# Optimization experiments

Hardware: AMD Instinct MI355X
Metric: run time of the kernel (lower is better)

The kernel has to match this reference:

```python
import math
import jax, jax.numpy as jnp
from jax import lax
import numpy as np

D_MODEL = 2048
BATCH = 4
SEQ = 2048
DEPTH = 4

N_MIXERS = 4
MIX_WIDTH = D_MODEL
GROUP_W = MIX_WIDTH // N_MIXERS
S5_CH_PER_GROUP = 16
S5_GROUPS = GROUP_W // S5_CH_PER_GROUP
S5_STATE = 64
S5_DT_MIN = 0.001
S5_DT_MAX = 0.1
POOL_WINDOWS = (2, 4, 8, 16)
POOL_CH = GROUP_W // len(POOL_WINDOWS)
CONV_WIDTH = 31
ATT_HEADS = 8
ATT_HEAD_DIM = GROUP_W // ATT_HEADS
DILATED_PATTERNS = ((128, 1), (512, 4), (2048, 16))
ATT_BLOCK = 128
REL_BUCKETS = 32
REL_MAX_DIST = 2048
MEM_LEN = 256
X_HEADS = 4
X_HEAD_DIM = 128
X_WIDTH = X_HEADS * X_HEAD_DIM
D_FF = 4 * D_MODEL
NORM_EPS = 1e-6
NEG_INF = -1e30
IN_WIDTH = GROUP_W + GROUP_W + 2 * GROUP_W + 3 * GROUP_W


F32 = jnp.float32


def rmsnorm(x, g):
    xf = x.astype(F32)
    y = xf * lax.rsqrt(jnp.mean(xf * xf, axis=-1, keepdims=True) + NORM_EPS)
    return (y * g.astype(F32)).astype(x.dtype)


def layernorm(x, g, b):
    xf = x.astype(F32)
    xc = xf - jnp.mean(xf, axis=-1, keepdims=True)
    y = xc * lax.rsqrt(jnp.mean(xc * xc, axis=-1, keepdims=True) + NORM_EPS)
    return (y * g.astype(F32) + b.astype(F32)).astype(x.dtype)


def group_rmsnorm(y, g, out_dtype):
    Bsz, L, _ = y.shape
    yf = y.astype(F32).reshape(Bsz, L, N_MIXERS, GROUP_W)
    yf = yf * lax.rsqrt(jnp.mean(yf * yf, axis=-1, keepdims=True) + NORM_EPS)
    return (yf.reshape(Bsz, L, MIX_WIDTH) * g.astype(F32)).astype(out_dtype)


def _cmul(ar, ai, br, bi):
    return ar * br - ai * bi, ar * bi + ai * br


def s5_mixer(u, lam_re, lam_im, log_dt, b_re, b_im, c_re, c_im, d_skip, w_glu):
    Bsz, L, _ = u.shape
    uf = u.astype(F32).reshape(Bsz, L, S5_GROUPS, S5_CH_PER_GROUP)
    lr = lam_re.astype(F32)
    li = lam_im.astype(F32)
    dt = jnp.exp(log_dt.astype(F32))[:, None]
    mag = jnp.exp(lr * dt)
    ab_r, ab_i = mag * jnp.cos(li * dt), mag * jnp.sin(li * dt)
    den = lr * lr + li * li
    nr, ni = ab_r - 1.0, ab_i
    f_r = (nr * lr + ni * li) / den
    f_i = (ni * lr - nr * li) / den
    bb_r, bb_i = _cmul(f_r[..., None], f_i[..., None], b_re.astype(F32), b_im.astype(F32))
    bu_r = jnp.einsum('gnc,blgc->blgn', bb_r, uf)
    bu_i = jnp.einsum('gnc,blgc->blgn', bb_i, uf)
    a_r = jnp.broadcast_to(ab_r, bu_r.shape)
    a_i = jnp.broadcast_to(ab_i, bu_i.shape)

    def combine(e1, e2):
        a1r, a1i, b1r, b1i = e1
        a2r, a2i, b2r, b2i = e2
        ar, ai = _cmul(a2r, a2i, a1r, a1i)
        br, bi = _cmul(a2r, a2i, b1r, b1i)
        return ar, ai, br + b2r, bi + b2i

    _, _, xr, xi = lax.associative_scan(combine, (a_r, a_i, bu_r, bu_i), axis=1)
    y = jnp.einsum('gcn,blgn->blgc', c_re.astype(F32), xr) - jnp.einsum('gcn,blgn->blgc', c_im.astype(F32), xi)
    y = y.reshape(Bsz, L, GROUP_W) + d_skip.astype(F32) * uf.reshape(Bsz, L, GROUP_W)
    g = jax.nn.gelu(y)
    out = g * jax.nn.sigmoid(jnp.einsum('blc,cd->bld', g, w_glu.astype(F32)))
    return out.astype(u.dtype)


def pool_mixer(u, pool_w, pool_scale):
    Bsz, L, _ = u.shape
    uf = u.astype(F32).reshape(Bsz, L, len(POOL_WINDOWS), POOL_CH)
    cs = jnp.cumsum(uf, axis=1)
    t = jnp.arange(L)
    pooled = []
    for gi, w in enumerate(POOL_WINDOWS):
        c = cs[:, :, gi]
        shifted = jnp.pad(c, ((0, 0), (w, 0), (0, 0)))[:, :L]
        cnt = jnp.minimum(t + 1, w).astype(F32)[None, :, None]
        pooled.append((c - shifted) / cnt - uf[:, :, gi])
    p = jnp.stack(pooled, axis=2)
    y = jnp.einsum('blgc,gcd->blgd', p, pool_w.astype(F32)).reshape(Bsz, L, GROUP_W)
    return (y * pool_scale.astype(F32)).astype(u.dtype)


def conv_mixer(u, w_dw, b_dw, ln_g, ln_b, w_pw):
    val, gate = jnp.split(u, 2, axis=-1)
    h = val * jax.nn.sigmoid(gate)
    h = lax.conv_general_dilated(h, w_dw[:, None, :], window_strides=(1,),
                                 padding=((CONV_WIDTH - 1, 0),),
                                 dimension_numbers=('NWC', 'WIO', 'NWC'),
                                 feature_group_count=GROUP_W) + b_dw
    h = jax.nn.silu(layernorm(h, ln_g, ln_b))
    return jnp.einsum('blc,cd->bld', h, w_pw)


def _t5_bucket(dist):
    n = np.maximum(dist, 0)
    max_exact = REL_BUCKETS // 2
    large = max_exact + (np.log(np.maximum(n, 1) / max_exact) / np.log(REL_MAX_DIST / max_exact)
                         * (REL_BUCKETS - max_exact)).astype(np.int64)
    large = np.minimum(large, REL_BUCKETS - 1)
    return np.where(n < max_exact, n, large).astype(np.int32)


def _dilated_branch(q, k, v, rel_bias, window, dilation):
    Bsz, L, H, E = q.shape
    Ls = L // dilation
    nb = -(-Ls // ATT_BLOCK)
    pad = nb * ATT_BLOCK - Ls

    def to_sub(t):
        t = t.reshape(Bsz, Ls, dilation, H, E).transpose(0, 2, 3, 1, 4)
        return jnp.pad(t, ((0, 0), (0, 0), (0, 0), (0, pad), (0, 0)))

    def band(t):
        t = jnp.pad(t, ((0, 0), (0, 0), (0, 0), (ATT_BLOCK, 0), (0, 0)))
        t = t.reshape(Bsz, dilation, H, nb + 1, ATT_BLOCK, E)
        return jnp.concatenate([t[:, :, :, :-1], t[:, :, :, 1:]], axis=4)

    qb = to_sub(q).reshape(Bsz, dilation, H, nb, ATT_BLOCK, E)
    kb = band(to_sub(k))
    vb = band(to_sub(v))
    s = jnp.einsum('bdhnqe,bdhnke->bdhnqk', qb, kb, preferred_element_type=F32) * (E ** -0.5)
    a_idx = np.arange(ATT_BLOCK)[:, None]
    b_idx = np.arange(2 * ATT_BLOCK)[None, :]
    sub_dist = a_idx + ATT_BLOCK - b_idx
    key_idx = np.arange(nb)[:, None, None] * ATT_BLOCK - ATT_BLOCK + b_idx[None]
    valid = (sub_dist >= 0) & (sub_dist <= window // dilation) & (key_idx >= 0)
    bucket = _t5_bucket(sub_dist * dilation)
    bias = jnp.transpose(rel_bias[jnp.asarray(bucket)], (2, 0, 1)).astype(F32)
    s = s + bias[None, None, :, None]
    s = jnp.where(jnp.asarray(valid)[None, None, None], s, NEG_INF)
    m = jnp.max(s, axis=-1, keepdims=True)
    p = jnp.exp(s - m)
    den = jnp.sum(p, axis=-1, keepdims=True)
    o = jnp.einsum('bdhnqk,bdhnke->bdhnqe', p, vb.astype(F32)) / den
    lse = (m + jnp.log(den))[..., 0]
    o = o.reshape(Bsz, dilation, H, nb * ATT_BLOCK, E)[:, :, :, :Ls]
    o = o.transpose(0, 3, 1, 2, 4).reshape(Bsz, L, H, E)
    lse = lse.reshape(Bsz, dilation, H, nb * ATT_BLOCK)[:, :, :, :Ls]
    lse = lse.transpose(0, 3, 1, 2).reshape(Bsz, L, H)
    return o, lse


def dilated_attention(qkv, rel_bias):
    Bsz, L, _ = qkv.shape
    q, k, v = [t.reshape(Bsz, L, ATT_HEADS, ATT_HEAD_DIM) for t in jnp.split(qkv, 3, axis=-1)]
    outs, lses = [], []
    for window, dilation in DILATED_PATTERNS:
        o, lse = _dilated_branch(q, k, v, rel_bias, window, dilation)
        outs.append(o)
        lses.append(lse)
    wts = jax.nn.softmax(jnp.stack(lses, axis=0), axis=0)
    o = jnp.einsum('pblh,pblhe->blhe', wts, jnp.stack(outs, axis=0))
    return o.reshape(Bsz, L, GROUP_W).astype(qkv.dtype)


def cross_attention(h, mem_n, w_xq, w_xk, w_xv, w_xo):
    Bsz, L, _ = h.shape
    M = mem_n.shape[1]
    q = jnp.einsum('bld,de->ble', h, w_xq).reshape(Bsz, L, X_HEADS, X_HEAD_DIM)
    k = jnp.einsum('bmd,de->bme', mem_n, w_xk).reshape(Bsz, M, X_HEADS, X_HEAD_DIM)
    v = jnp.einsum('bmd,de->bme', mem_n, w_xv).reshape(Bsz, M, X_HEADS, X_HEAD_DIM)
    s = jnp.einsum('blhe,bmhe->bhlm', q, k, preferred_element_type=F32) * (X_HEAD_DIM ** -0.5)
    p = jax.nn.softmax(s, axis=-1)
    o = jnp.einsum('bhlm,bmhe->blhe', p, v.astype(F32)).reshape(Bsz, L, X_WIDTH).astype(h.dtype)
    return jnp.einsum('ble,ed->bld', o, w_xo)


def setup_inputs(seed: int = 0) -> dict:
    key = jax.random.key(seed)
    ks = iter(jax.random.split(key, 48))

    def nrm(shape, scale):
        return jax.random.normal(next(ks), shape, F32) * scale

    def gain(shape):
        return 1.0 + nrm(shape, 0.02)

    x = nrm((BATCH, SEQ, D_MODEL), 1.0)
    mem = nrm((BATCH, MEM_LEN, D_MODEL), 1.0)
    rel_bias = nrm((REL_BUCKETS, ATT_HEADS), 0.2)
    mem_norm_g = gain((D_MODEL,))
    norm_mix_g = gain((DEPTH, D_MODEL))
    w_in = nrm((DEPTH, D_MODEL, IN_WIDTH), D_MODEL ** -0.5)
    s5_lam_re = -0.5 * jnp.exp(nrm((DEPTH, S5_GROUPS, S5_STATE), 0.02))
    s5_lam_im = math.pi * jnp.arange(S5_STATE, dtype=F32) + nrm((DEPTH, S5_GROUPS, S5_STATE), 0.02)
    s5_log_dt = jax.random.uniform(next(ks), (DEPTH, S5_GROUPS), F32,
                                   math.log(S5_DT_MIN), math.log(S5_DT_MAX))
    s5_b_re = nrm((DEPTH, S5_GROUPS, S5_STATE, S5_CH_PER_GROUP), (2 * S5_CH_PER_GROUP) ** -0.5)
    s5_b_im = nrm((DEPTH, S5_GROUPS, S5_STATE, S5_CH_PER_GROUP), (2 * S5_CH_PER_GROUP) ** -0.5)
    s5_c_re = nrm((DEPTH, S5_GROUPS, S5_CH_PER_GROUP, S5_STATE), 0.5)
    s5_c_im = nrm((DEPTH, S5_GROUPS, S5_CH_PER_GROUP, S5_STATE), 0.5)
    s5_d = nrm((DEPTH, GROUP_W), 1.0)
    s5_w_glu = nrm((DEPTH, GROUP_W, GROUP_W), GROUP_W ** -0.5)
    pool_w = nrm((DEPTH, len(POOL_WINDOWS), POOL_CH, POOL_CH), POOL_CH ** -0.5)
    pool_scale = gain((DEPTH, GROUP_W))
    conv_w_dw = nrm((DEPTH, CONV_WIDTH, GROUP_W), CONV_WIDTH ** -0.5)
    conv_b_dw = nrm((DEPTH, GROUP_W), 0.02)
    conv_ln_g = gain((DEPTH, GROUP_W))
    conv_ln_b = nrm((DEPTH, GROUP_W), 0.02)
    conv_w_pw = nrm((DEPTH, GROUP_W, GROUP_W), GROUP_W ** -0.5)
    grp_norm_g = gain((DEPTH, MIX_WIDTH))
    w_out = nrm((DEPTH, MIX_WIDTH, D_MODEL), MIX_WIDTH ** -0.5)
    norm_x_g = gain((DEPTH, D_MODEL))
    w_xq = nrm((DEPTH, D_MODEL, X_WIDTH), D_MODEL ** -0.5)
    w_xk = nrm((DEPTH, D_MODEL, X_WIDTH), D_MODEL ** -0.5)
    w_xv = nrm((DEPTH, D_MODEL, X_WIDTH), D_MODEL ** -0.5)
    w_xo = nrm((DEPTH, X_WIDTH, D_MODEL), X_WIDTH ** -0.5)
    norm_mlp_g = gain((DEPTH, D_MODEL))
    w_up = nrm((DEPTH, D_MODEL, D_FF), D_MODEL ** -0.5)
    w_down = nrm((DEPTH, D_FF, D_MODEL), D_FF ** -0.5)
# ... rest of the reference not shown
```

## Files before the change

kernel.hip:

```cpp
#include <hip/hip_runtime.h>
#include <hip/hip_cooperative_groups.h>
#include <cstdio>
#include <cstdint>
namespace cg = cooperative_groups;

#ifndef N_LAYERS_RUN
#define N_LAYERS_RUN 4
#endif
#ifndef GEMM_REPS
#define GEMM_REPS 1
#endif
#ifndef MIX_REPS
#define MIX_REPS 1
#endif
#ifndef NORM_REPS
#define NORM_REPS 1
#endif
#ifndef P3_REPS
#define P3_REPS 1
#endif
#ifndef P9_REPS
#define P9_REPS 1
#endif
#ifndef SYNC_REPS
// ... 159 lines not shown
    __device__ __forceinline__ size_t a_extra(const Unit& u) const { return (size_t)(u.pn >> 1) * ((size_t)T * 512 * 2); }
    __device__ __forceinline__ size_t b_extra(const Unit&) const { return 0; }
};
struct SplitOrder {
    int G, c;
    __device__ bool next(int i, Unit& u) const { const int L = i * G + c; if (L >= 256) return false; u.pm = L >> 3; u.pn = L & 7; return true; }
    __device__ __forceinline__ size_t a_extra(const Unit& u) const { return (size_t)(u.pn >> 1) * 512 * 2; }
    __device__ __forceinline__ size_t b_extra(const Unit& u) const { return (size_t)(u.pn >> 1) * 512 * 2 - (size_t)(u.pn & ~1) * ((size_t)256 * D * 2); }
};
__device__ __forceinline__ unsigned cvt_pk_bf16(float lo, float hi) { unsigned r; asm volatile("v_cvt_pk_bf16_f32 %0, %1, %2" : "=v"(r) : "v"(lo), "v"(hi)); return r; }

template <int ACT  > struct EpiBf16 {
    static constexpr bool PERM = true;
    bf16_t* O; int ldc; float scale; const float* ss;
    __device__ __forceinline__ void operator()(const f32x4 (&acc)[2][2][4][2], const Unit& u, int wr, int wc, int fr, int fq) const {
        const int row0 = u.pm * BM + wr * 64 + fr, col0 = u.pn * BM + wc * 32 + 8 * fq;
        float rsv[2][4];
        if (ss) {
            f32x4 p0[2][4], p1[2][4];
#pragma unroll
            for (int ai = 0; ai < 2; ++ai)
#pragma unroll
                for (int m = 0; m < 4; ++m) { const float* sp = ss + (size_t)(row0 + ai * HALF + m * 16) * 32 + fq * 8; p0[ai][m] = *(const f32x4*)sp; p1[ai][m] = *(const f32x4*)(sp + 4); }
#pragma unroll
            for (int ai = 0; ai < 2; ++ai)
#pragma unroll
                for (int m = 0; m < 4; ++m) { float t = ((p0[ai][m][0] + p0[ai][m][1]) + (p0[ai][m][2] + p0[ai][m][3])) + ((p1[ai][m][0] + p1[ai][m][1]) + (p1[ai][m][2] + p1[ai][m][3]));
                    t += __shfl_xor(t, 16); t += __shfl_xor(t, 32);
                    rsv[ai][m] = scale / sqrtf(t * (1.0f / D) + EPS); }
        } else {
#pragma unroll
            for (int ai = 0; ai < 2; ++ai)
#pragma unroll
                for (int m = 0; m < 4; ++m) rsv[ai][m] = scale;
        }
#pragma unroll
        for (int ai = 0; ai < 2; ++ai)
#pragma unroll
            for (int m = 0; m < 4; ++m) { const int row = row0 + ai * HALF + m * 16; bf16_t* rowp = O + (size_t)row * ldc + col0;
                const float rs = rsv[ai][m];
#pragma unroll
                for (int bj = 0; bj < 2; ++bj) { f32x4 v0 = acc[ai][bj][m][0] * rs, v1 = acc[ai][bj][m][1] * rs;
                    if (ACT == 1) {
#pragma unroll
                        for (int e = 0; e < 4; ++e) { float a = fmaxf(v0[e], 0.f), b = fmaxf(v1[e], 0.f); v0[e] = a * a; v1[e] = b * b; } }
                    u32x4 o; o.x = cvt_pk_bf16(v0[0], v0[1]); o.y = cvt_pk_bf16(v0[2], v0[3]); o.z = cvt_pk_bf16(v1[0], v1[1]); o.w = cvt_pk_bf16(v1[2], v1[3]);
                    *(u32x4*)(rowp + bj * HALF) = o; } }
    }
};
struct EpiWin {
    static constexpr bool PERM = true;
    bf16_t* P; const float* ss;
    __device__ __forceinline__ void operator()(const f32x4 (&acc)[2][2][4][2], const Unit& u, int wr, int wc, int fr, int fq) const {
        const int row0 = u.pm * BM + wr * 64 + fr;
        float rsv[2][4];
        {
            f32x4 p0[2][4], p1[2][4];
#pragma unroll
            for (int ai = 0; ai < 2; ++ai)
#pragma unroll
                for (int m = 0; m < 4; ++m) { const float* sp = ss + (size_t)(row0 + ai * HALF + m * 16) * 32 + fq * 8; p0[ai][m] = *(const f32x4*)sp; p1[ai][m] = *(const f32x4*)(sp + 4); }
#pragma unroll
            for (int ai = 0; ai < 2; ++ai)
#pragma unroll
                for (int m = 0; m < 4; ++m) { float t = ((p0[ai][m][0] + p0[ai][m][1]) + (p0[ai][m][2] + p0[ai][m][3])) + ((p1[ai][m][0] + p1[ai][m][1]) + (p1[ai][m][2] + p1[ai][m][3]));
                    t += __shfl_xor(t, 16); t += __shfl_xor(t, 32);
                    rsv[ai][m] = 1.0f / sqrtf(t * (1.0f / D) + EPS); }
        }
#pragma unroll
        for (int ai = 0; ai < 2; ++ai)
#pragma unroll
            for (int m = 0; m < 4; ++m) { const int row = row0 + ai * HALF + m * 16; const float rs = rsv[ai][m];
#pragma unroll
                for (int bj = 0; bj < 2; ++bj) { const f32x4 v0 = acc[ai][bj][m][0] * rs, v1 = acc[ai][bj][m][1] * rs;
                    u32x4 o; o.x = cvt_pk_bf16(v0[0], v0[1]); o.y = cvt_pk_bf16(v0[2], v0[3]); o.z = cvt_pk_bf16(v1[0], v1[1]); o.w = cvt_pk_bf16(v1[2], v1[3]);
                    bf16_t* dst;
                    if (u.pn < 4) { const int colg = u.pn * BM + bj * HALF + wc * 32 + 8 * fq; dst = P + (size_t)(colg >> 9) * ((size_t)T * 512) + (size_t)row * 512 + (colg & 511); }
                    else if (u.pn < 8) { const int colc = (u.pn - 4) * BM + bj * HALF + wc * 32 + 8 * fq; dst = P + PJ_UC + (size_t)row * 1024 + colc; }
                    else { const int which = (u.pn - 8) >> 1, hd = ((u.pn - 8) & 1) * 4 + 2 * bj + (wc >> 1), dim = 32 * (wc & 1) + 8 * fq, bb = row >> 11, ll = row & 2047;
                        dst = P + PJ_QKV + ((size_t)(((which * 4 + bb) * 8 + hd) * SEQ + ll)) * 64 + dim; }
                    *(u32x4*)dst = o; } }
    }
};
template <int MB  > struct EpiRes {
    static constexpr bool PERM = false;
    const float* Hin; float* Hout; bf16_t* Hb; float* ss; const float* ssin;
    __device__ __forceinline__ void operator()(const f32x4 (&acc)[2][2][4][2], const Unit& u, int wr, int wc, int fr, int fq) const {
        const int row0 = u.pm * BM + wr * 64 + fr, col0 = u.pn * BM + wc * 32 + 4 * fq;
        float rsc[2][4];
        if (ssin) {
#pragma unroll
            for (int ai = 0; ai < 2; ++ai) {
                f32x4 q0[4], q1[4];
#pragma unroll
                for (int m = 0; m < 4; ++m) { const float* sp = ssin + (size_t)(row0 + ai * HALF + m * 16) * 32 + fq * 8; q0[m] = *(const f32x4*)sp; q1[m] = *(const f32x4*)(sp + 4); }
#pragma unroll
                for (int m = 0; m < 4; ++m) { float t = ((q0[m][0] + q0[m][1]) + (q0[m][2] + q0[m][3])) + ((q1[m][0] + q1[m][1]) + (q1[m][2] + q1[m][3]));
                    t += __shfl_xor(t, 16); t += __shfl_xor(t, 32); rsc[ai][m] = 1.0f / (t * (1.0f / D) + EPS); }
                asm volatile("" ::: "memory");
            }
        } else {
#pragma unroll
            for (int ai = 0; ai < 2; ++ai)
#pragma unroll
                for (int m = 0; m < 4; ++m) rsc[ai][m] = 1.0f;
        }
#pragma unroll
        for (int ai = 0; ai < 2; ++ai)
#pragma unroll
        for (int mh = 0; mh < 4; mh += MB) {
            f32x4 hv[MB][2][2];
#pragma unroll
            for (int m = 0; m < MB; ++m)
#pragma unroll
                for (int bj = 0; bj < 2; ++bj)
#pragma unroll
                    for (int n = 0; n < 2; ++n) hv[m][bj][n] = *(const f32x4*)(Hin + (size_t)(row0 + ai * HALF + (mh + m) * 16) * D + col0 + bj * HALF + n * 16);
#pragma unroll
            for (int m = 0; m < MB; ++m) { const int row = row0 + ai * HALF + (mh + m) * 16; const size_t off = (size_t)row * D + col0; float sq = 0.f;
                const float rs1 = rsc[ai][mh + m];
#pragma unroll
                for (int bj = 0; bj < 2; ++bj)
#pragma unroll
                    for (int n = 0; n < 2; ++n) { const size_t idx = off + bj * HALF + n * 16; const f32x4 o = hv[m][bj][n] + acc[ai][bj][mh + m][n] * rs1;
                        *(f32x4*)(Hout + idx) = o; sq += o[0] * o[0] + o[1] * o[1] + o[2] * o[2] + o[3] * o[3];
                        if (Hb) { u32x2 w; w.x = cvt_pk_bf16(o[0], o[1]); w.y = cvt_pk_bf16(o[2], o[3]); *(u32x2*)(Hb + idx) = w; } }
                if (ss) { sq += __shfl_xor(sq, 16); sq += __shfl_xor(sq, 32); if (fq == 0) ss[(size_t)row * 32 + u.pn * 4 + wc] = sq; } }
        }
    }
    __device__ __forceinline__ void gs(const f32x4 (&acc)[2][2][4][2], const Unit& u, int wr, int wc, int fr, int fq, const PG8_LAS float* rtab) const {
        const int row0 = u.pm * BM + wr * 64 + fr, col0 = u.pn * BM + wc * 32 + 4 * fq;
#pragma unroll
        for (int ai = 0; ai < 2; ++ai)
#pragma unroll
        for (int mh = 0; mh < 4; mh += MB) {
            f32x4 hv[MB][2][2];
#pragma unroll
            for (int m = 0; m < MB; ++m)
#pragma unroll
                for (int bj = 0; bj < 2; ++bj)
#pragma unroll
                    for (int n = 0; n < 2; ++n) hv[m][bj][n] = *(const f32x4*)(Hin + (size_t)(row0 + ai * HALF + (mh + m) * 16) * D + col0 + bj * HALF + n * 16);
#pragma unroll
            for (int m = 0; m < MB; ++m) { const int rl = ai * HALF + wr * 64 + (mh + m) * 16 + fr, row = u.pm * BM + rl; const size_t off = (size_t)row * D + col0; float sq = 0.f;
                const float rs1 = rtab[3 * 256 + rl];
#pragma unroll
                for (int bj = 0; bj < 2; ++bj)
#pragma unroll
                    for (int n = 0; n < 2; ++n) { const size_t idx = off + bj * HALF + n * 16; const f32x4 o = hv[m][bj][n] + acc[ai][bj][mh + m][n] * rs1;
                        *(f32x4*)(Hout + idx) = o; sq += o[0] * o[0] + o[1] * o[1] + o[2] * o[2] + o[3] * o[3];
                        if (Hb) { u32x2 w; w.x = cvt_pk_bf16(o[0], o[1]); w.y = cvt_pk_bf16(o[2], o[3]); *(u32x2*)(Hb + idx) = w; } }
                if (ss) { sq += __shfl_xor(sq, 16); sq += __shfl_xor(sq, 32); if (fq == 0) ss[(size_t)row * 32 + u.pn * 4 + wc] = sq; } }
        }
    }
};
struct EpiPart {
    static constexpr bool PERM = false;
    float* Q;
    __device__ __forceinline__ void operator()(const f32x4 (&acc)[2][2][4][2], const Unit& u, int wr, int wc, int fr, int fq) const {
        const int row0 = u.pm * BM + wr * 64 + fr, col0 = (u.pn & 1) * BM + wc * 32 + 4 * fq;
        float* base = Q + (size_t)(u.pn >> 1) * ((size_t)T * 512);
#pragma unroll
        for (int ai = 0; ai < 2; ++ai)
#pragma unroll
            for (int m = 0; m < 4; ++m) { float* rowp = base + (size_t)(row0 + ai * HALF + m * 16) * 512 + col0;
#pragma unroll
                for (int bj = 0; bj < 2; ++bj)
#pragma unroll
                    for (int n = 0; n < 2; ++n) *(f32x4*)(rowp + bj * HALF + n * 16) = acc[ai][bj][m][n]; }
    }
};
struct EpiSmall {
    static constexpr bool PERM = true;
    bf16_t* Y; const bf16_t* Gm; const float* pscale; float* ssg;
    __device__ __forceinline__ void operator()(const f32x4 (&acc)[2][2][4][2], const Unit& u, int wr, int wc, int fr, int fq) const {
        const int kind = u.pn >> 1;
        const int row0 = u.pm * BM + wr * 64 + fr, colk = (u.pn & 1) * BM + wc * 32 + 8 * fq;
        f32x4 ps[2][2];
        if (kind == 1) {
#pragma unroll
            for (int bj = 0; bj < 2; ++bj) { ps[bj][0] = *(const f32x4*)(pscale + colk + bj * HALF); ps[bj][1] = *(const f32x4*)(pscale + colk + bj * HALF + 4); } }
#pragma unroll
        for (int ai = 0; ai < 2; ++ai) {
            u32x4 gv[4][2];
            if (kind == 0) {
#pragma unroll
                for (int m = 0; m < 4; ++m)
#pragma unroll
                    for (int bj = 0; bj < 2; ++bj) gv[m][bj] = *(const u32x4*)(Gm + (size_t)(row0 + ai * HALF + m * 16) * 512 + colk + bj * HALF); }
#pragma unroll
            for (int m = 0; m < 4; ++m) { const int row = row0 + ai * HALF + m * 16; float sq = 0.f;
#pragma unroll
                for (int bj = 0; bj < 2; ++bj) { f32x4 v0 = acc[ai][bj][m][0], v1 = acc[ai][bj][m][1]; const int c = colk + bj * HALF;
                    if (kind == 0) { const u32x4 g4 = gv[m][bj];
                        float g[8]; g[0] = __uint_as_float(g4.x << 16); g[1] = __uint_as_float(g4.x & 0xffff0000u); g[2] = __uint_as_float(g4.y << 16); g[3] = __uint_as_float(g4.y & 0xffff0000u);
                        g[4] = __uint_as_float(g4.z << 16); g[5] = __uint_as_float(g4.z & 0xffff0000u); g[6] = __uint_as_float(g4.w << 16); g[7] = __uint_as_float(g4.w & 0xffff0000u);
#pragma unroll
                        for (int e = 0; e < 4; ++e) { v0[e] = g[e] * sigmoidf_(v0[e]); v1[e] = g[4 + e] * sigmoidf_(v1[e]); } }
                    else if (kind == 1) { v0 = v0 * ps[bj][0]; v1 = v1 * ps[bj][1]; }
                    sq += (v0[0] * v0[0] + v0[1] * v0[1]) + (v0[2] * v0[2] + v0[3] * v0[3]) + (v1[0] * v1[0] + v1[1] * v1[1]) + (v1[2] * v1[2] + v1[3] * v1[3]);
                    u32x4 o; o.x = cvt_pk_bf16(v0[0], v0[1]); o.y = cvt_pk_bf16(v0[2], v0[3]); o.z = cvt_pk_bf16(v1[0], v1[1]); o.w = cvt_pk_bf16(v1[2], v1[3]);
                    *(u32x4*)(Y + (size_t)row * D + kind * 512 + c) = o; }
                sq += __shfl_xor(sq, 16); sq += __shfl_xor(sq, 32);
                if (fq == 0) ssg[(size_t)row * 32 + kind * 8 + (u.pn & 1) * 4 + wc] = sq; }
        }
    }
};

struct WinKvOrder {
    StaticOrder so; size_t a_delta, b_delta;
    __device__ bool next(int i, Unit& u) const {
        if (so.next(i, u)) return true;
        const int L = i * so.G + so.c - so.nwg; if (L >= 64) return false;
        u.pm = L & 3; u.pn = 14 + (L >> 2); return true;
    }
    __device__ __forceinline__ size_t a_extra(const Unit& u) const { return u.pn >= 14 ? a_delta : 0; }
    __device__ __forceinline__ size_t b_extra(const Unit& u) const { return u.pn >= 14 ? b_delta - (size_t)14 * ((size_t)256 * D * 2) : 0; }
};
struct EpiWinKv {
    static constexpr bool PERM = true;
    EpiWin win; EpiBf16<0> kv;
    __device__ __forceinline__ void operator()(const f32x4 (&acc)[2][2][4][2], const Unit& u, int wr, int wc, int fr, int fq) const {
        if (u.pn >= 14) { Unit v; v.pm = u.pm; v.pn = u.pn - 14; kv(acc, v, wr, wc, fr, fq); } else win(acc, u, wr, wc, fr, fq);
    }
};
template <class Epi, class Sched, bool ALIGN_EPI = true, bool SP2 = true, bool GS = false>
__device__ __forceinline__ void gemm_phase(PG8_LAS unsigned char* lds, const Gemm g, const Sched& S, const Epi& E, const float* gs_ss = nullptr) {
    const int tid = tid_fresh(), wid = __builtin_amdgcn_readfirstlane(tid >> 6), lane = tid & 63, wr = wid >> 2, wc = wid & 3, fr = lane & 15, fq = lane >> 4;
    const int K = g.K, nt = g.Kloop / BK;
    unsigned voffA[2], voffB[2];
#pragma unroll
    for (int i = 0; i < 2; ++i) { int R, C; stage_rc(tid * 16 + i * 8192, R, C); const int Rb = Epi::PERM ? ((R & ~31) + perm32(R & 31)) : R;
        voffA[i] = (unsigned)(R * K + C) * 2u; voffB[i] = (unsigned)(Rb * K + C) * 2u; }
    const size_t kstep = (size_t)(BK * 2);
    const size_t hstep = (size_t)HALF * K * 2;
    const size_t tstep = 2 * hstep;
    const unsigned ldsw = (unsigned)wid * 1024u;
    const int aoff = lds_byte(wr * 64 + fr, fq * 8), boff = lds_byte(wc * 32 + fr, fq * 8);
#define PG8_GS_BUILD(uu, par) do { if constexpr (GS) { const int _row = tid >> 1, _g0 = (tid & 1) * 2; \
        const float* _sp = gs_ss + ((size_t)((uu).pm * BM + _row)) * 32 + _g0 * 8; \
        const f32x4 _a0 = *(const f32x4*)_sp, _a1 = *(const f32x4*)(_sp + 4), _b0 = *(const f32x4*)(_sp + 8), _b1 = *(const f32x4*)(_sp + 12); \
        const float _s0 = ((_a0[0] + _a0[1]) + (_a0[2] + _a0[3])) + ((_a1[0] + _a1[1]) + (_a1[2] + _a1[3])), _s1 = ((_b0[0] + _b0[1]) + (_b0[2] + _b0[3])) + ((_b1[0] + _b1[1]) + (_b1[2] + _b1[3])); \
        PG8_LAS float* _t = (PG8_LAS float*)(lds + STAGE_BYTES + (par) * 4096); \
        _t[_g0 * 256 + _row] = 1.0f / sqrtf(_s0 * (1.0f / 512.0f) + EPS); _t[(_g0 + 1) * 256 + _row] = 1.0f / sqrtf(_s1 * (1.0f / 512.0f) + EPS); } } while (0)
#define PG8_GS_SCALE(gb, par) do { if constexpr (GS) { const PG8_LAS float* _t = (const PG8_LAS float*)(lds + STAGE_BYTES + (par) * 4096); \
        _Pragma("unroll") for (int _ai = 0; _ai < 2; ++_ai) _Pragma("unroll") for (int _m = 0; _m < 4; ++_m) { const int _rl = _ai * HALF + wr * 64 + _m * 16 + fr; \
            const float _f = _t[(gb) * 256 + _rl] / _t[((gb) + 1) * 256 + _rl]; \
            _Pragma("unroll") for (int _bj = 0; _bj < 2; ++_bj) _Pragma("unroll") for (int _n = 0; _n < 2; ++_n) acc[_ai][_bj][_m][_n] = acc[_ai][_bj][_m][_n] * _f; } } } while (0)
#define PG8_SA(b, h) (((b) * 2 + (h)) * HTB)
#define PG8_SB(b, h) ((4 + (b) * 2 + (h)) * HTB)
#define PG8_STAGE(bufoff, gbase, voff) do { _Pragma("unroll") for (int _i = 0; _i < 2; ++_i) \
        __builtin_amdgcn_global_load_lds((const unsigned*)((const char*)(gbase) + (voff)[_i]), (PG8_LAS unsigned*)(lds + (bufoff) + ldsw + _i * 8192), 16, 0, 0); } while (0)
#define PG8_LDA(dst, b, h) do { _Pragma("unroll") for (int m = 0; m < 4; ++m) _Pragma("unroll") for (int k = 0; k < 2; ++k) dst[m][k] = *(const PG8_LAS bf16x8*)(lds + PG8_SA(b, h) + aoff + m * 2048 + k * 1024); } while (0)
#define PG8_LDB(dst, b, h) do { _Pragma("unroll") for (int n = 0; n < 2; ++n) _Pragma("unroll") for (int k = 0; k < 2; ++k) dst[n][k] = *(const PG8_LAS bf16x8*)(lds + PG8_SB(b, h) + boff + n * 2048 + k * 1024); } while (0)
#define PG8_MMA(ai, bj, At, Bt) do { __builtin_amdgcn_s_setprio(1); _Pragma("unroll") for (int m = 0; m < 4; ++m) _Pragma("unroll") for (int n = 0; n < 2; ++n) _Pragma("unroll") for (int k = 0; k < 2; ++k) \
        acc[ai][bj][m][n] = __builtin_amdgcn_mfma_f32_16x16x32_bf16(Bt[n][k], At[m][k], acc[ai][bj][m][n], 0, 0, 0); __builtin_amdgcn_s_setprio(0); } while (0)
#define PG8_WAIT_V(n) asm volatile("s_waitcnt vmcnt(" #n ")" ::: "memory")
#define PG8_WAIT_L(n) asm volatile("s_waitcnt lgkmcnt(" #n ")" ::: "memory")
#define PG8_BAR __builtin_amdgcn_s_barrier()
#define PG8_SCHED __builtin_amdgcn_sched_barrier(0)
    Unit cur, nxt; int ui = 0;
    if (!S.next(0, cur)) return;
    f32x4 acc[2][2][4][2];
#pragma unroll
    for (int a = 0; a < 2; ++a)
#pragma unroll
        for (int b = 0; b < 2; ++b)
#pragma unroll
            for (int m = 0; m < 4; ++m)
#pragma unroll
                for (int n = 0; n < 2; ++n) acc[a][b][m][n] = (f32x4){0.f, 0.f, 0.f, 0.f};
    bf16x8 At[4][2], B0[2][2], B1[2][2];
    const char* cA = (const char*)g.A + S.a_extra(cur) + (size_t)cur.pm * tstep; const char* cB = (const char*)g.Bt + S.b_extra(cur) + (size_t)cur.pn * tstep;
    int gpar = 0;
    PG8_GS_BUILD(cur, 0);
    if constexpr (SP2) {
        PG8_STAGE(PG8_SB(0, 0), cB, voffB); PG8_STAGE(PG8_SB(0, 1), cB + hstep, voffB); PG8_STAGE(PG8_SA(0, 0), cA, voffA); PG8_STAGE(PG8_SA(0, 1), cA + hstep, voffA);
        if (wr == 1) PG8_BAR;
        PG8_WAIT_V(2); PG8_BAR;
        PG8_STAGE(PG8_SB(1, 0), cB + kstep, voffB); PG8_STAGE(PG8_SA(1, 0), cA + kstep, voffA); PG8_STAGE(PG8_SB(1, 1), cB + hstep + kstep, voffB);
        PG8_WAIT_V(6); PG8_BAR;
    } else {
        PG8_STAGE(PG8_SB(0, 0), cB, voffB); PG8_STAGE(PG8_SA(0, 0), cA, voffA); PG8_STAGE(PG8_SB(0, 1), cB + hstep, voffB); PG8_STAGE(PG8_SA(0, 1), cA + hstep, voffA);
        if (wr == 1) PG8_BAR;
        PG8_WAIT_V(4); PG8_BAR;
        PG8_STAGE(PG8_SB(1, 0), cB + kstep, voffB); PG8_STAGE(PG8_SA(1, 0), cA + kstep, voffA); PG8_STAGE(PG8_SB(1, 1), cB + hstep + kstep, voffB);
        PG8_WAIT_V(6); PG8_BAR;
    }
    for (;;) {
        const bool has_next = S.next(ui + 1, nxt);
        const char* nA = has_next ? (const char*)g.A + S.a_extra(nxt) + (size_t)nxt.pm * tstep : cA; const char* nB = has_next ? (const char*)g.Bt + S.b_extra(nxt) + (size_t)nxt.pn * tstep : cB;
        for (int t = 0; t < nt; t += 2) {
            const bool last = (t == nt - 2);
            const char* a1 = cA + (size_t)(t + 1) * kstep;
            const char* a2 = last ? nA : cA + (size_t)(t + 2) * kstep; const char* b2 = last ? nB : cB + (size_t)(t + 2) * kstep;
            const char* a3 = a2 + kstep; const char* b3 = b2 + kstep;
            if constexpr (SP2) {
            PG8_LDB(B0, 0, 0); PG8_LDB(B1, 0, 1); PG8_SCHED; PG8_LDA(At, 0, 0); PG8_STAGE(PG8_SA(1, 1), a1 + hstep, voffA);
            PG8_WAIT_V(8); PG8_WAIT_L(0); PG8_BAR; PG8_MMA(0, 0, At, B0); PG8_MMA(0, 1, At, B1); PG8_BAR; PG8_SCHED;
            PG8_LDA(At, 0, 1); PG8_STAGE(PG8_SB(0, 0), b2, voffB); PG8_STAGE(PG8_SB(0, 1), b2 + hstep, voffB); PG8_STAGE(PG8_SA(0, 0), a2, voffA);
            PG8_WAIT_V(8); PG8_WAIT_L(0); PG8_BAR; PG8_MMA(1, 0, At, B0); PG8_MMA(1, 1, At, B1); PG8_BAR; PG8_SCHED;
            PG8_LDB(B0, 1, 0); PG8_LDB(B1, 1, 1); PG8_SCHED; PG8_LDA(At, 1, 0); PG8_STAGE(PG8_SA(0, 1), a2 + hstep, voffA);
            PG8_WAIT_V(8); PG8_WAIT_L(0); PG8_BAR; PG8_MMA(0, 0, At, B0); PG8_MMA(0, 1, At, B1); PG8_BAR; PG8_SCHED;
            PG8_LDA(At, 1, 1); PG8_STAGE(PG8_SB(1, 0), b3, voffB); PG8_STAGE(PG8_SB(1, 1), b3 + hstep, voffB); PG8_STAGE(PG8_SA(1, 0), a3, voffA);
            PG8_WAIT_V(8); PG8_WAIT_L(0); PG8_BAR; PG8_MMA(1, 0, At, B0); PG8_MMA(1, 1, At, B1); PG8_BAR; PG8_SCHED;
            } else {
// ... 547 lines not shown
    const int row0 = item * 32, b = row0 / SEQ, l0 = row0 % SEQ;
#pragma unroll
    for (int i = 0; i < 6; ++i) {
        const int ci = tid + i * 512, rr = ci >> 6, c8 = ci & 63, ll = l0 - 16 + rr;
        u32x4 v = (u32x4){0u, 0u, 0u, 0u};
        if (ll >= 0) v = *(const u32x4*)(proj + PJ_UB + (size_t)(b * SEQ + ll) * 512 + c8 * 8);
        f32x4* d = (f32x4*)(ut + rr * 512 + c8 * 8);
        d[0] = (f32x4){__uint_as_float(v.x << 16), __uint_as_float(v.x & 0xffff0000u), __uint_as_float(v.y << 16), __uint_as_float(v.y & 0xffff0000u)};
        d[1] = (f32x4){__uint_as_float(v.z << 16), __uint_as_float(v.z & 0xffff0000u), __uint_as_float(v.w << 16), __uint_as_float(v.w & 0xffff0000u)};
    }
    __syncthreads();
    float sum = 0.f;
    for (int s = 1; s <= w; ++s) sum += ut[(16 - s) * 512 + ch];
    for (int t = 0; t < 32; ++t) {
        const int l = l0 + t;
        const float cur = ut[(16 + t) * 512 + ch];
        sum += cur - ut[(16 + t - w) * 512 + ch];
        const int cnt = (l + 1 < w) ? (l + 1) : w;
        P[(size_t)(row0 + t) * 512 + ch] = f2bf(sum / (float)cnt - cur);
    }
    __syncthreads();
}
constexpr int CV_HG = 0, CV_CV = 46 * 512 * 4;
__device__ __forceinline__ void conv_item(PP p, unsigned char* shm, int item, int l) {
    const bf16_t* proj = (const bf16_t*)(p->ws + WS_PROJ);
    bf16_t* HC = (bf16_t*)(p->ws + WS_GPH) + (size_t)2 * T * 512;
    float* hg = (float*)(shm + CV_HG); float* cv = (float*)(shm + CV_CV);
    const int tid = tid_fresh(), c = tid, row0 = item * 16, b = row0 / SEQ, l0 = row0 % SEQ;
#pragma unroll
    for (int i = 0; i < 6; ++i) {
        const int ci = tid + i * 512, rr = ci >> 6, c8 = ci & 63, ll = l0 - 30 + rr;
        if (rr < 46) {
            u32x4 v = (u32x4){0u, 0u, 0u, 0u}, gt = v;
            if (ll >= 0) { const bf16_t* rp = proj + PJ_UC + (size_t)(b * SEQ + ll) * 1024 + c8 * 8; v = *(const u32x4*)rp; gt = *(const u32x4*)(rp + 512); }
            float vf[8], gf[8];
            vf[0] = __uint_as_float(v.x << 16); vf[1] = __uint_as_float(v.x & 0xffff0000u); vf[2] = __uint_as_float(v.y << 16); vf[3] = __uint_as_float(v.y & 0xffff0000u);
            vf[4] = __uint_as_float(v.z << 16); vf[5] = __uint_as_float(v.z & 0xffff0000u); vf[6] = __uint_as_float(v.w << 16); vf[7] = __uint_as_float(v.w & 0xffff0000u);
            gf[0] = __uint_as_float(gt.x << 16); gf[1] = __uint_as_float(gt.x & 0xffff0000u); gf[2] = __uint_as_float(gt.y << 16); gf[3] = __uint_as_float(gt.y & 0xffff0000u);
            gf[4] = __uint_as_float(gt.z << 16); gf[5] = __uint_as_float(gt.z & 0xffff0000u); gf[6] = __uint_as_float(gt.w << 16); gf[7] = __uint_as_float(gt.w & 0xffff0000u);
            f32x4* d = (f32x4*)(hg + rr * 512 + c8 * 8);
            d[0] = (f32x4){vf[0] * sigmoidf_(gf[0]), vf[1] * sigmoidf_(gf[1]), vf[2] * sigmoidf_(gf[2]), vf[3] * sigmoidf_(gf[3])};
            d[1] = (f32x4){vf[4] * sigmoidf_(gf[4]), vf[5] * sigmoidf_(gf[5]), vf[6] * sigmoidf_(gf[6]), vf[7] * sigmoidf_(gf[7])};
        }
    }
    float wdw[31];
#pragma unroll
    for (int j = 0; j < 31; ++j) wdw[j] = p->in[17][((size_t)l * 31 + j) * 512 + c];
    const float bias = p->in[18][(size_t)l * 512 + c];
    __syncthreads();
    for (int t = 0; t < 16; ++t) {
        float acc = bias, acc2 = 0.f;
#pragma unroll
        for (int j = 0; j < 30; j += 2) { acc += wdw[j] * hg[(t + j) * 512 + c]; acc2 += wdw[j + 1] * hg[(t + j + 1) * 512 + c]; }
        acc += wdw[30] * hg[(t + 30) * 512 + c];
        cv[t * 512 + c] = acc + acc2;
    }
    __syncthreads();
    const int w = c >> 6, lane = c & 63;
    for (int tk = 0; tk < 2; ++tk) {
        const int t = w * 2 + tk;
        const f32x4 v0 = *(const f32x4*)(cv + t * 512 + lane * 8), v1 = *(const f32x4*)(cv + t * 512 + lane * 8 + 4);
        float s = v0[0] + v0[1] + v0[2] + v0[3] + v1[0] + v1[1] + v1[2] + v1[3];
        const float mean = wave_sum(s) * (1.0f / 512.0f);
        const f32x4 d0 = v0 - mean, d1 = v1 - mean;
        float s2 = d0[0] * d0[0] + d0[1] * d0[1] + d0[2] * d0[2] + d0[3] * d0[3] + d1[0] * d1[0] + d1[1] * d1[1] + d1[2] * d1[2] + d1[3] * d1[3];
        const float rstd = 1.0f / sqrtf(wave_sum(s2) * (1.0f / 512.0f) + EPS);
        const f32x4 g0 = *(const f32x4*)(p->in[19] + (size_t)l * 512 + lane * 8), g1 = *(const f32x4*)(p->in[19] + (size_t)l * 512 + lane * 8 + 4);
        const f32x4 b0 = *(const f32x4*)(p->in[20] + (size_t)l * 512 + lane * 8), b1 = *(const f32x4*)(p->in[20] + (size_t)l * 512 + lane * 8 + 4);
        float o[8];
#pragma unroll
        for (int e = 0; e < 4; ++e) { const float y0 = d0[e] * rstd * g0[e] + b0[e], y1 = d1[e] * rstd * g1[e] + b1[e]; o[e] = y0 * sigmoidf_(y0); o[4 + e] = y1 * sigmoidf_(y1); }
        u32x4 ov; ov.x = pk2(o[0], o[1]); ov.y = pk2(o[2], o[3]); ov.z = pk2(o[4], o[5]); ov.w = pk2(o[6], o[7]);
        *(u32x4*)(HC + (size_t)(row0 + t) * 512 + lane * 8) = ov;
    }
    __syncthreads();
}

__device__ __forceinline__ void unpack8(const u32x4 v, float (&f)[8]) {
    f[0] = __uint_as_float(v.x << 16); f[1] = __uint_as_float(v.x & 0xffff0000u); f[2] = __uint_as_float(v.y << 16); f[3] = __uint_as_float(v.y & 0xffff0000u);
    f[4] = __uint_as_float(v.z << 16); f[5] = __uint_as_float(v.z & 0xffff0000u); f[6] = __uint_as_float(v.w << 16); f[7] = __uint_as_float(v.w & 0xffff0000u);
}
struct CbTok { u32x4 ob[3]; float ls[3]; };
__device__ __forceinline__ void cb_load(CbTok& k, const bf16_t* ob, const float* lse, int t, int lane) {
#pragma unroll
    for (int g = 0; g < 3; ++g) { k.ob[g] = *(const u32x4*)(ob + ((size_t)g * T + t) * 512 + lane * 8); k.ls[g] = lse[((size_t)g * T + t) * 8 + (lane >> 3)]; }
}
__device__ __forceinline__ void phase_combine(PP p) {
    const int lane = tid_fresh() & 63, gw = bid_fresh() * 8 + (tid_fresh() >> 6), NGW = gridDim.x * 8;
    const bf16_t* ob = (const bf16_t*)(p->ws + WS_OB); const float* lse = (const float*)(p->ws + WS_LSE);
    bf16_t* y = (bf16_t*)(p->ws + WS_YN); float* ssg = (float*)(p->ws + WS_SSG);
    CbTok cur, nxt;
    if (gw < T) cb_load(cur, ob, lse, gw, lane);
    for (int t = gw; t < T; t += NGW) {
        const bool more = (t + NGW) < T;
        if (more) cb_load(nxt, ob, lse, t + NGW, lane);
        const float lm = fmaxf(cur.ls[0], fmaxf(cur.ls[1], cur.ls[2]));
        const float e0 = __expf(cur.ls[0] - lm), e1 = __expf(cur.ls[1] - lm), e2 = __expf(cur.ls[2] - lm), ei = 1.0f / (e0 + e1 + e2);
        float o0[8], o1[8], o2[8], v[8];
        unpack8(cur.ob[0], o0); unpack8(cur.ob[1], o1); unpack8(cur.ob[2], o2);
        float sq = 0.f;
#pragma unroll
        for (int e = 0; e < 8; ++e) { v[e] = (e0 * o0[e] + e1 * o1[e] + e2 * o2[e]) * ei; sq += v[e] * v[e]; }
        sq = wave_sum(sq);
        u32x4 ov; ov.x = pk2(v[0], v[1]); ov.y = pk2(v[2], v[3]); ov.z = pk2(v[4], v[5]); ov.w = pk2(v[6], v[7]);
        *(u32x4*)(y + (size_t)t * D + 1536 + lane * 8) = ov;
        if (lane < 8) ssg[(size_t)t * 32 + 24 + lane] = (lane == 0) ? sq : 0.f;
        if (more) cur = nxt;
    }
}

__global__ void __launch_bounds__(512, 2) hymba_fwd(Params p_unused) {
    extern __shared__ __attribute__((aligned(16))) unsigned char shm[];
    cg::grid_group grid = cg::this_grid();
    volatile LAS unsigned* xst = (volatile LAS unsigned*)(LAS unsigned char*)(shm + LDS_BYTES - 16);
    if (threadIdx.x == 0) { xst[0] = 0u; xst[1] = 0u; }
    __syncthreads();
    XcdBarrier xbar;
    { PP p = get_pp(); unsigned* barw = (unsigned*)(p->ws + WS_BAR); xbar = xcd_barrier_post(barw, xst);
      if (p->ws == nullptr) grid.sync(); }

    for (int rep = 0; rep < P0_REPS; ++rep) phase0(get_pp(), shm);
    GSYNC();

    for (int l = 0; l < N_LAYERS_RUN; ++l) {
        if (l == 0) { PP p = get_pp(); unsigned char* ws = p->ws;
          pg8::WinKvOrder S; S.so.init(T, INW, (int)gridDim.x, (int)bid_fresh()); S.a_delta = WS_MEMN - WS_XN; S.b_delta = WS_WKV - WS_WIN;
          pg8::Gemm g{(const bf16_t*)(ws + WS_XN), (const bf16_t*)(ws + WS_WIN), T, INW, D, D};
          pg8::EpiWinKv E{{(bf16_t*)(ws + WS_PROJ), (const float*)(ws + WS_SS)}, {(bf16_t*)(ws + WS_KV), 4096, 1.0f, nullptr}};
          pg8::gemm_phase<pg8::EpiWinKv, pg8::WinKvOrder>((PG8_LAS unsigned char*)shm, g, S, E); }
        else { PP p = get_pp(); unsigned char* ws = p->ws;
          pg8::EpiWin E{(bf16_t*)(ws + WS_PROJ), (const float*)(ws + WS_SS) + (size_t)(3 * l) * T * 32};
          run_gemm(shm, (const bf16_t*)(ws + WS_XN), (const bf16_t*)(ws + WS_WIN) + (size_t)l * INW * D, T, INW, D, E); }
        GSYNC();
        for (int rep = 0; rep < MIX_REPS; ++rep) {
            dil_attn_units(shm, bid_fresh(), (int)gridDim.x);
            int it0 = bid_fresh(); while (it0 < 1536) it0 += gridDim.x;
            for (int it = it0; it < 1536 + 512 + 256 + 512; it += gridDim.x) {
                PP p = get_pp();
                if (it < 2048) s5_pass1_item(p, shm, it - 1536, l);
                else if (it < 2304) pool_item(p, shm, it - 2048);
                else conv_item(p, shm, it - 2304, l);
            }
        }
        GSYNC();
        for (int rep = 0; rep < P3_REPS; ++rep) for (int it = bid_fresh(); it < 512; it += gridDim.x) s5_pass2_item(get_pp(), shm, it, l);
        for (int rep = 0; rep < NORM_REPS; ++rep) phase_combine(get_pp());
        GSYNC();
        { PP p = get_pp(); unsigned char* ws = p->ws;
          pg8::SmallOrder S{(int)gridDim.x, (int)bid_fresh()};
          pg8::Gemm g{(const bf16_t*)(ws + WS_GPH), (const bf16_t*)(ws + WS_WSM) + (size_t)l * 1536 * 512, T, 1536, 512, 512};
          pg8::EpiSmall E{(bf16_t*)(ws + WS_YN), (const bf16_t*)(ws + WS_GPH), p->in[16] + (size_t)l * 512, (float*)(ws + WS_SSG)};
          pg8::gemm_phase<pg8::EpiSmall, pg8::SmallOrder>((PG8_LAS unsigned char*)shm, g, S, E); }
        GSYNC();
        { PP p = get_pp(); unsigned char* ws = p->ws; float* hbuf = (float*)(ws + WS_H);
          pg8::EpiRes<4> E{(l == 0) ? p->in[0] : hbuf, hbuf, (bf16_t*)(ws + WS_XN), (float*)(ws + WS_SS) + (size_t)(1 + 3 * l) * T * 32, nullptr};
          pg8::StaticOrder S; S.init(T, D, (int)gridDim.x, (int)bid_fresh());
          pg8::Gemm g{(const bf16_t*)(ws + WS_YN), (const bf16_t*)(ws + WS_WOUT) + (size_t)l * D * D, T, D, D, D};
          pg8::gemm_phase<pg8::EpiRes<4>, pg8::StaticOrder, true, true, true>((PG8_LAS unsigned char*)shm, g, S, E, (const float*)(ws + WS_SSG)); }
        GSYNC();
        { PP p = get_pp(); unsigned char* ws = p->ws;
          pg8::SplitOrder S{(int)gridDim.x, (int)bid_fresh()};
          pg8::Gemm g{(const bf16_t*)(ws + WS_XN), (const bf16_t*)(ws + WS_WXQ) + (size_t)l * 512 * D, T, 512, D, 512};
          pg8::EpiPart E{(float*)(ws + WS_QP)};
          pg8::gemm_phase<pg8::EpiPart, pg8::SplitOrder>((PG8_LAS unsigned char*)shm, g, S, E); }
        GSYNC();
        for (int rep = 0; rep < P9_REPS; ++rep) for (int it = bid_fresh(); it < 256; it += gridDim.x) cross_attn_unit(get_pp(), shm, it, l);
        GSYNC();
        { PP p = get_pp(); unsigned char* ws = p->ws; float* hbuf = (float*)(ws + WS_H);
          pg8::EpiRes<4> E{hbuf, hbuf, (bf16_t*)(ws + WS_XN), (float*)(ws + WS_SS) + (size_t)(2 + 3 * l) * T * 32, nullptr};
          run_gemm(shm, (const bf16_t*)(ws + WS_OX), (const bf16_t*)(ws + WS_WXO) + (size_t)l * D * 512, T, D, 512, E); }
        GSYNC();
        { PP p = get_pp(); unsigned char* ws = p->ws;
          pg8::EpiBf16<1> E{(bf16_t*)(ws + WS_ACT), DFF, 1.0f, nullptr};
          run_gemm(shm, (const bf16_t*)(ws + WS_XN), (const bf16_t*)(ws + WS_WUP) + (size_t)l * DFF * D, T, DFF, D, E); }
        GSYNC();
        { PP p = get_pp(); unsigned char* ws = p->ws; float* hbuf = (float*)(ws + WS_H);
          pg8::EpiRes<2> E{hbuf, hbuf, (bf16_t*)(ws + WS_XN), (float*)(ws + WS_SS) + (size_t)(3 + 3 * l) * T * 32, (const float*)(ws + WS_SS) + (size_t)(2 + 3 * l) * T * 32};
          run_gemm(shm, (const bf16_t*)(ws + WS_ACT), (const bf16_t*)(ws + WS_WDN) + (size_t)l * D * DFF, T, D, DFF, E); }
        GSYNC();
    }
    {
        PP p = get_pp(); const float* hbuf = (const float*)(p->ws + WS_H); const float* gf = p->in[32]; float* outp = p->out;
        const int lane = tid_fresh() & 63, gw = bid_fresh() * 8 + (tid_fresh() >> 6), NGW = gridDim.x * 8;
        for (int r = gw; r < T; r += NGW) rms_row_f32(hbuf + (size_t)r * D, gf, outp + (size_t)r * D, lane);
    }
}

extern "C" void kernel_launch(void* const* d_in, const int* in_sizes, int n_in, void* d_out, int out_size, void* d_ws, size_t ws_size, hipStream_t stream) {
    static int grid_blocks = 0;
    if (grid_blocks == 0) {
        if (n_in != 33 || ws_size < WS_END) { fprintf(stderr, "kernel_launch: unexpected n_in %d or ws_size %zu (need %zu)\n", n_in, ws_size, (size_t)WS_END); grid_blocks = -1; return; }
        int dev = 0, cus = 0, per_cu = 0;
        (void)hipGetDevice(&dev);
        (void)hipDeviceGetAttribute(&cus, hipDeviceAttributeMultiprocessorCount, dev);
        if (hipFuncSetAttribute((const void*)hymba_fwd, hipFuncAttributeMaxDynamicSharedMemorySize, LDS_BYTES) != hipSuccess) { fprintf(stderr, "kernel_launch: hipFuncSetAttribute failed\n"); }
        if (hipOccupancyMaxActiveBlocksPerMultiprocessor(&per_cu, (const void*)hymba_fwd, 512, LDS_BYTES) != hipSuccess || per_cu < 1) { fprintf(stderr, "kernel_launch: occupancy query says %d\n", per_cu); per_cu = 1; }
        (void)hipGetLastError();
        grid_blocks = cus * 1;
    }
    if (grid_blocks < 0) return;
    (void)hipMemsetAsync((unsigned char*)d_ws + WS_BAR, 0, 16384, stream);
    Params p{};
    for (int i = 0; i < 33; ++i) p.in[i] = (const float*)d_in[i];
    p.out = (float*)d_out; p.ws = (unsigned char*)d_ws;
    void* args[] = {&p};
    hipError_t e = hipLaunchCooperativeKernel((const void*)hymba_fwd, dim3(grid_blocks), dim3(512), args, LDS_BYTES, stream);
    if (e != hipSuccess) fprintf(stderr, "cooperative launch failed: %s (grid %d)\n", hipGetErrorString(e), grid_blocks);
}
```

Before: 4.011 ms.

## Store residual stream as bf16 hi/lo pair instead of fp32

The residual h is kept as two bf16 arrays (high part in the XN buffer, low remainder in the H buffer) instead of an fp32 buffer plus a separate bf16 copy. Residual GEMM epilogues read the hi+lo pair, add the accumulator, and write the new hi/lo split, which cuts one fp32 read and write per element per residual update. The final RMSNorm reconstructs h from the pair. Precision is close to fp32 through the split, but the epilogue does more arithmetic and the access layout changes to 8-wide per lane.

```diff
diff --git a/kernel.hip b/kernel.hip
--- a/kernel.hip
+++ b/kernel.hip
@@ -335,6 +335,79 @@
                         if (Hb) { u32x2 w; w.x = cvt_pk_bf16(o[0], o[1]); w.y = cvt_pk_bf16(o[2], o[3]); *(u32x2*)(Hb + idx) = w; } }
                 if (ss) { sq += __shfl_xor(sq, 16); sq += __shfl_xor(sq, 32); if (fq == 0) ss[(size_t)row * 32 + u.pn * 4 + wc] = sq; } }
         }
+    }
+};
+template <int MB  , bool F32IN> struct EpiRes2 {
+    static constexpr bool PERM = true;
+    const float* Xin; bf16_t* Hb; bf16_t* Hl; float* ss; const float* ssin;
+    __device__ __forceinline__ void core(const f32x4 (&acc)[2][2][4][2], const Unit& u, int wr, int wc, int fr, int fq, const float (&rsc)[2][4]) const {
+        const int row0 = u.pm * BM + wr * 64 + fr, col0 = u.pn * BM + wc * 32 + 8 * fq;
+#pragma unroll
+        for (int ai = 0; ai < 2; ++ai)
+#pragma unroll
+        for (int mh = 0; mh < 4; mh += MB) {
+            u32x4 va[MB][2], vb[MB][2];
+            f32x4 xa[MB][2], xb[MB][2];
+#pragma unroll
+            for (int m = 0; m < MB; ++m)
+#pragma unroll
+                for (int bj = 0; bj < 2; ++bj) { const size_t idx = (size_t)(row0 + ai * HALF + (mh + m) * 16) * D + col0 + bj * HALF;
+                    if (F32IN) { xa[m][bj] = *(const f32x4*)(Xin + idx); xb[m][bj] = *(const f32x4*)(Xin + idx + 4); }
+                    else { va[m][bj] = *(const u32x4*)(Hb + idx); vb[m][bj] = *(const u32x4*)(Hl + idx); } }
+#pragma unroll
+            for (int m = 0; m < MB; ++m) { const int row = row0 + ai * HALF + (mh + m) * 16; float sq = 0.f;
+                const float rs1 = rsc[ai][mh + m];
+#pragma unroll
+                for (int bj = 0; bj < 2; ++bj) { const size_t idx = (size_t)row * D + col0 + bj * HALF;
+                    float h[8];
+                    if (F32IN) { h[0] = xa[m][bj][0]; h[1] = xa[m][bj][1]; h[2] = xa[m][bj][2]; h[3] = xa[m][bj][3]; h[4] = xb[m][bj][0]; h[5] = xb[m][bj][1]; h[6] = xb[m][bj][2]; h[7] = xb[m][bj][3]; }
+                    else { const u32x4 a = va[m][bj], b = vb[m][bj];
+                        h[0] = __uint_as_float(a.x << 16) + __uint_as_float(b.x << 16); h[1] = __uint_as_float(a.x & 0xffff0000u) + __uint_as_float(b.x & 0xffff0000u);
+                        h[2] = __uint_as_float(a.y << 16) + __uint_as_float(b.y << 16); h[3] = __uint_as_float(a.y & 0xffff0000u) + __uint_as_float(b.y & 0xffff0000u);
+                        h[4] = __uint_as_float(a.z << 16) + __uint_as_float(b.z << 16); h[5] = __uint_as_float(a.z & 0xffff0000u) + __uint_as_float(b.z & 0xffff0000u);
+                        h[6] = __uint_as_float(a.w << 16) + __uint_as_float(b.w << 16); h[7] = __uint_as_float(a.w & 0xffff0000u) + __uint_as_float(b.w & 0xffff0000u); }
+                    float o[8];
+#pragma unroll
+                    for (int e = 0; e < 8; ++e) { o[e] = h[e] + acc[ai][bj][mh + m][e >> 2][e & 3] * rs1; sq += o[e] * o[e]; }
+                    u32x4 hi; hi.x = cvt_pk_bf16(o[0], o[1]); hi.y = cvt_pk_bf16(o[2], o[3]); hi.z = cvt_pk_bf16(o[4], o[5]); hi.w = cvt_pk_bf16(o[6], o[7]);
+                    u32x4 lo;
+                    lo.x = cvt_pk_bf16(o[0] - __uint_as_float(hi.x << 16), o[1] - __uint_as_float(hi.x & 0xffff0000u));
+                    lo.y = cvt_pk_bf16(o[2] - __uint_as_float(hi.y << 16), o[3] - __uint_as_float(hi.y & 0xffff0000u));
+                    lo.z = cvt_pk_bf16(o[4] - __uint_as_float(hi.z << 16), o[5] - __uint_as_float(hi.z & 0xffff0000u));
+                    lo.w = cvt_pk_bf16(o[6] - __uint_as_float(hi.w << 16), o[7] - __uint_as_float(hi.w & 0xffff0000u));
+                    *(u32x4*)(Hb + idx) = hi; *(u32x4*)(Hl + idx) = lo; }
+                sq += __shfl_xor(sq, 16); sq += __shfl_xor(sq, 32); if (fq == 0) ss[(size_t)row * 32 + u.pn * 4 + wc] = sq; }
+        }
+    }
+    __device__ __forceinline__ void operator()(const f32x4 (&acc)[2][2][4][2], const Unit& u, int wr, int wc, int fr, int fq) const {
+        const int row0 = u.pm * BM + wr * 64 + fr;
+        float rsc[2][4];
+        if (ssin) {
+#pragma unroll
+            for (int ai = 0; ai < 2; ++ai) {
+                f32x4 q0[4], q1[4];
+#pragma unroll
+                for (int m = 0; m < 4; ++m) { const float* sp = ssin + (size_t)(row0 + ai * HALF + m * 16) * 32 + fq * 8; q0[m] = *(const f32x4*)sp; q1[m] = *(const f32x4*)(sp + 4); }
+#pragma unroll
+                for (int m = 0; m < 4; ++m) { float t = ((q0[m][0] + q0[m][1]) + (q0[m][2] + q0[m][3])) + ((q1[m][0] + q1[m][1]) + (q1[m][2] + q1[m][3]));
+                    t += __shfl_xor(t, 16); t += __shfl_xor(t, 32); rsc[ai][m] = 1.0f / (t * (1.0f / D) + EPS); }
+                asm volatile("" ::: "memory");
+            }
+        } else {
+#pragma unroll
+            for (int ai = 0; ai < 2; ++ai)
+#pragma unroll
+                for (int m = 0; m < 4; ++m) rsc[ai][m] = 1.0f;
+        }
+        core(acc, u, wr, wc, fr, fq, rsc);
+    }
+    __device__ __forceinline__ void gs(const f32x4 (&acc)[2][2][4][2], const Unit& u, int wr, int wc, int fr, int fq, const PG8_LAS float* rtab) const {
+        float rsc[2][4];
+#pragma unroll
+        for (int ai = 0; ai < 2; ++ai)
+#pragma unroll
+            for (int m = 0; m < 4; ++m) rsc[ai][m] = rtab[3 * 256 + ai * HALF + wr * 64 + m * 16 + fr];
+        core(acc, u, wr, wc, fr, fq, rsc);
     }
 };
 struct EpiPart {
@@ -1188,11 +1261,13 @@
           pg8::EpiSmall E{(bf16_t*)(ws + WS_YN), (const bf16_t*)(ws + WS_GPH), p->in[16] + (size_t)l * 512, (float*)(ws + WS_SSG)};
           pg8::gemm_phase<pg8::EpiSmall, pg8::SmallOrder>((PG8_LAS unsigned char*)shm, g, S, E); }
         GSYNC();
-        { PP p = get_pp(); unsigned char* ws = p->ws; float* hbuf = (float*)(ws + WS_H);
-          pg8::EpiRes<4> E{(l == 0) ? p->in[0] : hbuf, hbuf, (bf16_t*)(ws + WS_XN), (float*)(ws + WS_SS) + (size_t)(1 + 3 * l) * T * 32, nullptr};
+        { PP p = get_pp(); unsigned char* ws = p->ws;
           pg8::StaticOrder S; S.init(T, D, (int)gridDim.x, (int)bid_fresh());
           pg8::Gemm g{(const bf16_t*)(ws + WS_YN), (const bf16_t*)(ws + WS_WOUT) + (size_t)l * D * D, T, D, D, D};
-          pg8::gemm_phase<pg8::EpiRes<4>, pg8::StaticOrder, true, true, true>((PG8_LAS unsigned char*)shm, g, S, E, (const float*)(ws + WS_SSG)); }
+          if (l == 0) { pg8::EpiRes2<2, true> E{p->in[0], (bf16_t*)(ws + WS_XN), (bf16_t*)(ws + WS_H), (float*)(ws + WS_SS) + (size_t)(1 + 3 * l) * T * 32, nullptr};
+            pg8::gemm_phase<pg8::EpiRes2<2, true>, pg8::StaticOrder, true, true, true>((PG8_LAS unsigned char*)shm, g, S, E, (const float*)(ws + WS_SSG)); }
+          else { pg8::EpiRes2<2, false> E{nullptr, (bf16_t*)(ws + WS_XN), (bf16_t*)(ws + WS_H), (float*)(ws + WS_SS) + (size_t)(1 + 3 * l) * T * 32, nullptr};
+            pg8::gemm_phase<pg8::EpiRes2<2, false>, pg8::StaticOrder, true, true, true>((PG8_LAS unsigned char*)shm, g, S, E, (const float*)(ws + WS_SSG)); } }
         GSYNC();
         { PP p = get_pp(); unsigned char* ws = p->ws;
           pg8::SplitOrder S{(int)gridDim.x, (int)bid_fresh()};
@@ -1202,23 +1277,36 @@
         GSYNC();
         for (int rep = 0; rep < P9_REPS; ++rep) for (int it = bid_fresh(); it < 256; it += gridDim.x) cross_attn_unit(get_pp(), shm, it, l);
         GSYNC();
-        { PP p = get_pp(); unsigned char* ws = p->ws; float* hbuf = (float*)(ws + WS_H);
-          pg8::EpiRes<4> E{hbuf, hbuf, (bf16_t*)(ws + WS_XN), (float*)(ws + WS_SS) + (size_t)(2 + 3 * l) * T * 32, nullptr};
+        { PP p = get_pp(); unsigned char* ws = p->ws;
+          pg8::EpiRes2<2, false> E{nullptr, (bf16_t*)(ws + WS_XN), (bf16_t*)(ws + WS_H), (float*)(ws + WS_SS) + (size_t)(2 + 3 * l) * T * 32, nullptr};
           run_gemm(shm, (const bf16_t*)(ws + WS_OX), (const bf16_t*)(ws + WS_WXO) + (size_t)l * D * 512, T, D, 512, E); }
         GSYNC();
         { PP p = get_pp(); unsigned char* ws = p->ws;
           pg8::EpiBf16<1> E{(bf16_t*)(ws + WS_ACT), DFF, 1.0f, nullptr};
           run_gemm(shm, (const bf16_t*)(ws + WS_XN), (const bf16_t*)(ws + WS_WUP) + (size_t)l * DFF * D, T, DFF, D, E); }
         GSYNC();
-        { PP p = get_pp(); unsigned char* ws = p->ws; float* hbuf = (float*)(ws + WS_H);
-          pg8::EpiRes<2> E{hbuf, hbuf, (bf16_t*)(ws + WS_XN), (float*)(ws + WS_SS) + (size_t)(3 + 3 * l) * T * 32, (const float*)(ws + WS_SS) + (size_t)(2 + 3 * l) * T * 32};
+        { PP p = get_pp(); unsigned char* ws = p->ws;
+          pg8::EpiRes2<2, false> E{nullptr, (bf16_t*)(ws + WS_XN), (bf16_t*)(ws + WS_H), (float*)(ws + WS_SS) + (size_t)(3 + 3 * l) * T * 32, (const float*)(ws + WS_SS) + (size_t)(2 + 3 * l) * T * 32};
           run_gemm(shm, (const bf16_t*)(ws + WS_ACT), (const bf16_t*)(ws + WS_WDN) + (size_t)l * D * DFF, T, D, DFF, E); }
         GSYNC();
     }
     {
-        PP p = get_pp(); const float* hbuf = (const float*)(p->ws + WS_H); const float* gf = p->in[32]; float* outp = p->out;
+        PP p = get_pp(); const bf16_t* hb = (const bf16_t*)(p->ws + WS_XN); const bf16_t* hl = (const bf16_t*)(p->ws + WS_H); const float* gf = p->in[32]; float* outp = p->out;
         const int lane = tid_fresh() & 63, gw = bid_fresh() * 8 + (tid_fresh() >> 6), NGW = gridDim.x * 8;
-        for (int r = gw; r < T; r += NGW) rms_row_f32(hbuf + (size_t)r * D, gf, outp + (size_t)r * D, lane);
+        for (int r = gw; r < T; r += NGW) {
+            float v[4][8]; float sq = 0.f;
+#pragma unroll
+            for (int j = 0; j < 4; ++j) { float a[8], b[8]; unpack8(*(const u32x4*)(hb + (size_t)r * D + (lane + 64 * j) * 8), a); unpack8(*(const u32x4*)(hl + (size_t)r * D + (lane + 64 * j) * 8), b);
+#pragma unroll
+                for (int e = 0; e < 8; ++e) { v[j][e] = a[e] + b[e]; sq += v[j][e] * v[j][e]; } }
+            sq = wave_sum(sq);
+            const float rs = 1.0f / sqrtf(sq * (1.0f / D) + EPS);
+#pragma unroll
+            for (int j = 0; j < 4; ++j) { const f32x4 g0 = *(const f32x4*)(gf + (lane + 64 * j) * 8), g1 = *(const f32x4*)(gf + (lane + 64 * j) * 8 + 4);
+                float* o = outp + (size_t)r * D + (lane + 64 * j) * 8;
+                *(f32x4*)o = (f32x4){v[j][0] * rs * g0[0], v[j][1] * rs * g0[1], v[j][2] * rs * g0[2], v[j][3] * rs * g0[3]};
+                *(f32x4*)(o + 4) = (f32x4){v[j][4] * rs * g1[0], v[j][5] * rs * g1[1], v[j][6] * rs * g1[2], v[j][7] * rs * g1[3]}; }
+        }
     }
 }
 
```

Result: faster. 3.892 ms (-3.0%).
